# Optimization experiments

Measured on AMD Instinct MI355X. Metric: run time of the kernel, lower is better.

Reference implementation:

```python
import jax
import jax.numpy as jnp
from jax import lax

D_MODEL = 1024
BATCH = 8
SEQ = 8192
DEPTH = 4

GRID_W = 64
CTX_LEN = 256
N_MIXERS = 3
N_ATTN_LAYERS = (DEPTH + 2) // N_MIXERS
N_POOL_LAYERS = (DEPTH + 1) // N_MIXERS
N_RET_LAYERS = DEPTH // N_MIXERS

ATTN_HEADS = 16
ATTN_KV_HEADS = 4
ATTN_GROUP = ATTN_HEADS // ATTN_KV_HEADS
HEAD_DIM = D_MODEL // ATTN_HEADS
WINDOW = 128
ATTN_BLOCK = 128
ROPE_BASE = 10000.0
NEG_INF = -1e30

POOL_WINDOWS = (2, 4, 8, 16)
POOL_GROUPS = len(POOL_WINDOWS)
POOL_GROUP_DIM = D_MODEL // POOL_GROUPS

RET_HEADS = 4
RET_DK = D_MODEL // RET_HEADS
RET_DV = 2 * RET_DK
RET_CHUNK = 128
RET_BWD_OFFSET = 0.5

FFN_HIDDEN = ((8 * D_MODEL + 3 * 256 - 1) // (3 * 256)) * 256
NORM_EPS = 1e-6


def rmsnorm(x, gain=None):
    xf = x.astype(jnp.float32)
    y = xf * lax.rsqrt(jnp.mean(xf * xf, axis=-1, keepdims=True) + NORM_EPS)
    if gain is not None:
        y = y * gain.astype(jnp.float32)
    return y.astype(x.dtype)


def pre_norm(xs, gain, shift, scale):
    return rmsnorm(xs, gain) * (1 + scale) + shift


def apply_rotary(x, cos, sin):
    half = x.shape[-1] // 2
    shape = (1, x.shape[1]) + (1,) * (x.ndim - 3) + (half,)
    cos = cos.reshape(shape).astype(x.dtype)
    sin = sin.reshape(shape).astype(x.dtype)
    x1, x2 = x[..., :half], x[..., half:]
    return jnp.concatenate([x1 * cos - x2 * sin, x2 * cos + x1 * sin], axis=-1)


def axial_rotary_tables(n_tokens):
    rows = n_tokens // GRID_W
    row = jnp.repeat(jnp.arange(rows, dtype=jnp.float32), GRID_W)
    col = jnp.tile(jnp.arange(GRID_W, dtype=jnp.float32), rows)
    n_freq = HEAD_DIM // 4
    inv = ROPE_BASE ** (-jnp.arange(n_freq, dtype=jnp.float32) / n_freq)
    ang = jnp.concatenate([row[:, None] * inv, col[:, None] * inv], axis=-1)
    return jnp.cos(ang), jnp.sin(ang)


def retention_rotary_tables(n_tokens):
    inv = ROPE_BASE ** (-jnp.linspace(0.0, 1.0, RET_DK // 2, dtype=jnp.float32))
    ang = jnp.arange(n_tokens, dtype=jnp.float32)[:, None] * inv
    return jnp.cos(ang), jnp.sin(ang)


def softmax_with_sink(logits, sink):
    full = jnp.concatenate([logits, jnp.broadcast_to(sink, logits.shape[:-1] + (1,))], axis=-1)
    return jax.nn.softmax(full, axis=-1)[..., :-1]


def banded_window_attention(q, k, v, k_ctx, v_ctx, sink):
    B, T = q.shape[:2]
    n_blk = T // ATTN_BLOCK
    span = 3 * ATTN_BLOCK
    pad = ((0, 0), (ATTN_BLOCK, ATTN_BLOCK), (0, 0), (0, 0))
    kp = jnp.pad(k, pad)
    vp = jnp.pad(v, pad)
    offs = jnp.arange(span) - ATTN_BLOCK
    rel = offs[None, :] - jnp.arange(ATTN_BLOCK)[:, None]
    near = jnp.abs(rel) <= WINDOW
    q_blocks = jnp.moveaxis(q.reshape((B, n_blk, ATTN_BLOCK) + q.shape[2:]), 1, 0)

    def one_block(args):
        qb, i = args
        start = i * ATTN_BLOCK
        kb = lax.dynamic_slice_in_dim(kp, start, span, axis=1)
        vb = lax.dynamic_slice_in_dim(vp, start, span, axis=1)
        key_pos = start + offs
        valid = near & ((key_pos >= 0) & (key_pos < T))[None, :]
        s_loc = jnp.einsum('bqkgd,bskd->bkgqs', qb, kb).astype(jnp.float32)
        s_loc = jnp.where(valid, s_loc, NEG_INF)
        s_ctx = jnp.einsum('bqkgd,bskd->bkgqs', qb, k_ctx).astype(jnp.float32)
        p = softmax_with_sink(jnp.concatenate([s_loc, s_ctx], axis=-1), sink).astype(v.dtype)
        return (jnp.einsum('bkgqs,bskd->bqkgd', p[..., :span], vb)
                + jnp.einsum('bkgqs,bskd->bqkgd', p[..., span:], v_ctx))

    out = lax.map(one_block, (q_blocks, jnp.arange(n_blk)))
    return jnp.moveaxis(out, 0, 1).reshape(B, T, ATTN_HEADS * HEAD_DIM)


def attention_mixer(h_ctx, h_lat, w_qkv, w_o, q_gain, k_gain, sink, need_ctx_out):
    q_cols = ATTN_HEADS * HEAD_DIM
    scale = HEAD_DIM ** -0.5
    sink_logit = sink.astype(jnp.float32).reshape(ATTN_KV_HEADS, ATTN_GROUP, 1, 1)

    def heads_q(q):
        B, T, _ = q.shape
        return rmsnorm(q.reshape(B, T, ATTN_KV_HEADS, ATTN_GROUP, HEAD_DIM), q_gain) * scale

    def heads_kv(kv):
        B, T, _ = kv.shape
        k, v = jnp.split(kv, 2, axis=-1)
        return (rmsnorm(k.reshape(B, T, ATTN_KV_HEADS, HEAD_DIM), k_gain),
                v.reshape(B, T, ATTN_KV_HEADS, HEAD_DIM))

    B, T, _ = h_lat.shape
    cos, sin = axial_rotary_tables(T)
    qkv = h_lat @ w_qkv
    q_l = apply_rotary(heads_q(qkv[..., :q_cols]), cos, sin)
    k_l, v_l = heads_kv(qkv[..., q_cols:])
    k_l = apply_rotary(k_l, cos, sin)
    if need_ctx_out:
        qkv_c = h_ctx @ w_qkv
        q_c = heads_q(qkv_c[..., :q_cols])
        k_c, v_c = heads_kv(qkv_c[..., q_cols:])
    else:
        k_c, v_c = heads_kv(h_ctx @ w_qkv[:, q_cols:])
    y_l = banded_window_attention(q_l, k_l, v_l, k_c, v_c, sink_logit) @ w_o
    if not need_ctx_out:
        return None, y_l
    L = h_ctx.shape[1]
    s = jnp.einsum('bqkgd,bskd->bkgqs', q_c, k_c).astype(jnp.float32)
    p = softmax_with_sink(s, sink_logit).astype(v_c.dtype)
    y_c = jnp.einsum('bkgqs,bskd->bqkgd', p, v_c).reshape(B, L, q_cols) @ w_o
    return y_c, y_l


def window_means(h, window):
    T = h.shape[1]
    cs = jnp.pad(jnp.cumsum(h.astype(jnp.float32), axis=1), ((0, 0), (1, 0), (0, 0)))
    t = jnp.arange(T)
    lo = jnp.maximum(t - window // 2, 0)
    hi = jnp.minimum(t + window // 2, T)
    s = jnp.take(cs, hi, axis=1) - jnp.take(cs, lo, axis=1)
    return (s / (hi - lo).astype(jnp.float32)[None, :, None]).astype(h.dtype)


def pool_mixer(h, w_group, layer_scale):
    B, T, _ = h.shape
    groups = jnp.split(h, POOL_GROUPS, axis=-1)
    pooled = jnp.stack([window_means(g, w) - g for g, w in zip(groups, POOL_WINDOWS)], axis=2)
    y = jnp.einsum('btgc,gcd->btgd', pooled, w_group).reshape(B, T, D_MODEL)
    return y * layer_scale


def retention_chunked(q, k, v, log_g, state):
    B, T, H, _ = q.shape
    dv = v.shape[-1]
    n = T // RET_CHUNK

    def to_chunks(a):
        return jnp.moveaxis(a.reshape(B, n, RET_CHUNK, H, a.shape[-1]), 1, 0)

    pos = jnp.arange(RET_CHUNK, dtype=jnp.float32)
    diff = pos[:, None] - pos[None, :]
    intra = jnp.where(diff >= 0, jnp.exp(jnp.maximum(diff, 0.0)[None] * log_g[:, None, None]), 0.0)
    q_dec = jnp.exp((pos[:, None] + 1.0) * log_g[None, :])[None, :, :, None]
    k_dec = jnp.exp((RET_CHUNK - 1.0 - pos)[:, None] * log_g[None, :])[None, :, :, None]
    chunk_dec = jnp.exp(RET_CHUNK * log_g)[None, :, None, None]

    def step(s, blk):
        qc, kc, vc = blk
        scores = jnp.einsum('bihd,bjhd->bhij', qc, kc) * intra
        y = (jnp.einsum('bhij,bjhv->bihv', scores, vc)
             + jnp.einsum('bihd,bhdv->bihv', qc, s) * q_dec)
        s = s * chunk_dec + jnp.einsum('bjhd,bjhv->bhdv', kc * k_dec, vc)
        return s, y

    state, ys = lax.scan(step, state, (to_chunks(q), to_chunks(k), to_chunks(v)))
    return jnp.moveaxis(ys, 0, 1).reshape(B, T, H, dv), state


def retention_mixer(h_ctx, h_lat, w_in, w_o, need_ctx_out):
    hk = RET_HEADS * RET_DK
    hv = RET_HEADS * RET_DV
    qkv_cols = 2 * hk + hv
    heads = jnp.arange(RET_HEADS, dtype=jnp.float32)
    log_g_f = jnp.log1p(-jnp.exp2(-5.0 - heads))
    log_g_b = jnp.log1p(-jnp.exp2(-5.0 - RET_BWD_OFFSET - heads))

    def project_qkv(h, rotate):
        B, T, _ = h.shape
        qkv = h @ w_in[:, :qkv_cols]
        q = qkv[..., :hk].reshape(B, T, RET_HEADS, RET_DK)
        k = qkv[..., hk:2 * hk].reshape(B, T, RET_HEADS, RET_DK) * (RET_DK ** -0.5)
        v = qkv[..., 2 * hk:].reshape(B, T, RET_HEADS, RET_DV)
        if rotate:
            cos, sin = retention_rotary_tables(T)
            q = apply_rotary(q, cos, sin)
            k = apply_rotary(k, cos, sin)
        return q, k, v

    def combine(h, y_f, y_b):
        B, T, _ = h.shape
        g_f, g_b = jnp.split(h @ w_in[:, qkv_cols:], 2, axis=-1)
        y = (jax.nn.silu(g_f) * rmsnorm(y_f).reshape(B, T, hv).astype(h.dtype)
             + jax.nn.silu(g_b) * rmsnorm(y_b).reshape(B, T, hv).astype(h.dtype))
        return y @ w_o

    def flip(a):
        return jnp.flip(a, axis=1)

    B = h_lat.shape[0]
    zeros = jnp.zeros((B, RET_HEADS, RET_DK, RET_DV), jnp.float32)
    q_c, k_c, v_c = project_qkv(h_ctx, rotate=False)
    yc_f, s_f = retention_chunked(q_c, k_c, v_c, log_g_f, zeros)
    yc_b, s_b = retention_chunked(flip(q_c), flip(k_c), flip(v_c), log_g_b, zeros)
    q_l, k_l, v_l = project_qkv(h_lat, rotate=True)
    yl_f, _ = retention_chunked(q_l, k_l, v_l, log_g_f, s_f)
    yl_b, _ = retention_chunked(flip(q_l), flip(k_l), flip(v_l), log_g_b, s_b)
    y_l = combine(h_lat, yl_f, flip(yl_b))
    y_c = combine(h_ctx, yc_f, flip(yc_b)) if need_ctx_out else None
    return y_c, y_l


def swiglu(h, w_gate, w_up, w_down):
    return (jax.nn.silu(h @ w_gate) * (h @ w_up)) @ w_down


def setup_inputs(seed: int = 0) -> dict:
    key = jax.random.key(seed)
    ks = jax.random.split(key, 20)

    def nrm(k, shape, scale):
        return jax.random.normal(k, shape, jnp.float32) * scale

    qkv_cols = (ATTN_HEADS + 2 * ATTN_KV_HEADS) * HEAD_DIM
    ret_cols = 2 * RET_HEADS * RET_DK + 3 * RET_HEADS * RET_DV
    return {
        'x': nrm(ks[0], (BATCH, SEQ, D_MODEL), 1.0),
        'c': nrm(ks[1], (BATCH, D_MODEL), 1.0),
        'ctx': nrm(ks[2], (BATCH, CTX_LEN, D_MODEL), 1.0),
        'c_ctx': nrm(ks[3], (D_MODEL,), 1.0),
        'ada_w': nrm(ks[4], (DEPTH, D_MODEL, 6 * D_MODEL), 0.5 * D_MODEL ** -0.5),
        'ada_b': nrm(ks[5], (DEPTH, 6 * D_MODEL), 0.02),
        'norm_mix': 1.0 + nrm(ks[6], (DEPTH, D_MODEL), 0.1),
        'norm_ffn': 1.0 + nrm(ks[7], (DEPTH, D_MODEL), 0.1),
        'attn_w_qkv': nrm(ks[8], (N_ATTN_LAYERS, D_MODEL, qkv_cols), D_MODEL ** -0.5),
        'attn_w_o': nrm(ks[9], (N_ATTN_LAYERS, ATTN_HEADS * HEAD_DIM, D_MODEL), (ATTN_HEADS * HEAD_DIM) ** -0.5),
        'attn_q_norm': 1.0 + nrm(ks[10], (N_ATTN_LAYERS, HEAD_DIM), 0.1),
        'attn_k_norm': 1.0 + nrm(ks[11], (N_ATTN_LAYERS, HEAD_DIM), 0.1),
        'attn_sink': nrm(ks[12], (N_ATTN_LAYERS, ATTN_HEADS), 1.0),
        'pool_w': nrm(ks[13], (N_POOL_LAYERS, POOL_GROUPS, POOL_GROUP_DIM, POOL_GROUP_DIM), POOL_GROUP_DIM ** -0.5),
# ... rest of the reference not shown
```

## Files before the change

### kernel.hip

```cpp
#include <hip/hip_runtime.h>
#include <hip/hip_cooperative_groups.h>
#include <cstdio>
#include <cstdint>
namespace cg = cooperative_groups;

#define DI __device__ __forceinline__
#define LAS __attribute__((address_space(3)))
typedef unsigned short bf16_t;
typedef short bf16x8 __attribute__((ext_vector_type(8)));
typedef short s16x4 __attribute__((ext_vector_type(4)));
typedef float f32x4 __attribute__((ext_vector_type(4)));
typedef float f32x16 __attribute__((ext_vector_type(16)));
typedef unsigned u32x4 __attribute__((ext_vector_type(4)));
typedef unsigned u32x2 __attribute__((ext_vector_type(2)));
typedef float f32x2_t __attribute__((ext_vector_type(2)));
typedef __bf16 bf16x2_t __attribute__((ext_vector_type(2)));
typedef short v4i16_t __attribute__((ext_vector_type(4)));

DI unsigned pk2(float lo, float hi) { f32x2_t v = {lo, hi}; bf16x2_t b = __builtin_convertvector(v, bf16x2_t); return __builtin_bit_cast(unsigned, b); }
DI float bflo(unsigned w) { return __uint_as_float(w << 16); }
DI float bfhi(unsigned w) { return __uint_as_float(w & 0xffff0000u); }
DI float silu_f(float x) { return x * __builtin_amdgcn_rcpf(1.0f + __expf(-x)); }
DI int crow(int reg, int h) { return (reg & 3) + 8 * (reg >> 2) + 4 * h; }
DI float shx(float v, int m, int lane) { return __int_as_float(__builtin_amdgcn_ds_bpermute((lane ^ m) << 2, __float_as_int(v))); }
DI float wave_sum(float v, int lane) {
#pragma unroll
    for (int o = 1; o < 64; o <<= 1) v += shx(v, o, lane);
    return v;
}
DI int opaque_tid(int wid0) { int l; asm volatile("v_mbcnt_lo_u32_b32 %0, -1, 0\n\tv_mbcnt_hi_u32_b32 %0, -1, %0" : "=v"(l)); return wid0 * 64 + l; }
DI int opq(int v) { asm volatile("" : "+v"(v)); return v; }
#define MFMA32(a, b, c) __builtin_amdgcn_mfma_f32_32x32x16_bf16((a), (b), (c), 0, 0, 0)
DI s16x4 trd(const LAS unsigned char* p) { return __builtin_bit_cast(s16x4, __builtin_amdgcn_ds_read_tr16_b64_v4i16((LAS v4i16_t*)p)); }
DI bf16x8 cat8(s16x4 lo, s16x4 hi) { return __builtin_shufflevector(lo, hi, 0, 1, 2, 3, 4, 5, 6, 7); }
DI bf16x8 pack8(const f32x16& x, int s) {
    u32x4 p; p.x = pk2(x[8 * s], x[8 * s + 1]); p.y = pk2(x[8 * s + 2], x[8 * s + 3]); p.z = pk2(x[8 * s + 4], x[8 * s + 5]); p.w = pk2(x[8 * s + 6], x[8 * s + 7]);
    return __builtin_bit_cast(bf16x8, p);
}

constexpr int DM = 1024, NB = 8, SEQ = 8192, CTXL = 256, FFH = 2816;
constexpr int MLAT = NB * SEQ, MCTX = NB * CTXL, MTOT = MLAT + MCTX;
constexpr int NTILE_M = MTOT / 256;
constexpr int MODW = 6 * DM;
constexpr int MHALF = 4 * SEQ + 4 * CTXL;
constexpr float NEPS = 1e-6f;

constexpr size_t MiB = 1u << 20;
constexpr size_t WS_MOD = 0;
constexpr size_t WS_ROPEA = 1 * MiB;
constexpr size_t WS_ROPER = 3 * MiB;
constexpr size_t WS_XC = 11 * MiB;
constexpr size_t WS_SS = 19 * MiB;
constexpr size_t WS_WQKV = 36 * MiB;
constexpr size_t WS_WAO = 42 * MiB;
constexpr size_t WS_WP = 46 * MiB;
constexpr size_t WS_WIN = 47 * MiB;
constexpr size_t WS_WRO = 63 * MiB;
constexpr size_t WS_WGU = 67 * MiB;
constexpr size_t WS_WD = 111 * MiB;
constexpr size_t WS_H = 133 * MiB;
constexpr size_t WS_BIG = 265 * MiB;
constexpr size_t WS_QKV = WS_BIG;
constexpr size_t WS_AO = WS_BIG + 198 * MiB;
constexpr size_t WS_HID = WS_BIG;
constexpr size_t WS_POOLED = WS_BIG;
constexpr size_t WS_RQKV = WS_BIG;
constexpr size_t WS_YF = WS_BIG + 264 * MiB;
constexpr size_t WS_YB = WS_BIG + 396 * MiB;
constexpr size_t WS_Z = WS_BIG + 528 * MiB;
constexpr size_t WS_END = WS_BIG + 660 * MiB;

// ... 302 lines not shown
#pragma unroll
    for (int j = 0; j < 4; ++j) { const int n = (lane >> 3) + 8 * j; const LAS float* s = scr + (8 * c) * 33 + n;
        u32x4 o; o.x = pk2(s[0 * 33], s[1 * 33]); o.y = pk2(s[2 * 33], s[3 * 33]); o.z = pk2(s[4 * 33], s[5 * 33]); o.w = pk2(s[6 * 33], s[7 * 33]);
        *(u32x4*)(dst + (size_t)(drow0 + n) * ldd + k0 + 8 * c) = o; }
    asm volatile("s_waitcnt lgkmcnt(0)" ::: "memory");
}
DI int dst_row_of(int kind, int n0) {
    if (kind == 0) return n0;
    if (kind == 1) return (n0 & ~255) + 128 * ((n0 >> 5) & 1) + 32 * ((n0 >> 6) & 3);
    return 256 * (n0 >> 7) + (n0 & 127) + (kind == 3 ? 128 : 0);
}
DI void transpose_matrix(const float* W, int K, int ldw, int col_off, int ncols, bf16_t* dst, int ldd, int drow_off, int kind, LAS float* scr, int lane, int gw, int NGW, int& cnt) {
    const int nblk = ncols / 32, nitems = (K / 64) * nblk;
    int first = (gw - (cnt % NGW) + NGW) % NGW;
    for (int it = first; it < nitems; it += NGW) {
        const int kb = it / nblk, nb = it % nblk;
        transpose_item(W, ldw, 64 * kb, col_off + 32 * nb, dst, ldd, drow_off + dst_row_of(kind, 32 * nb), scr, lane);
    }
    cnt += nitems;
}

DI void prenorm_phase(const float* xl, const float* xc, const float* gain, const float* modl, int shi, int sci, bf16_t* H, int G, int bid, int wid0) {
    const int tid = opaque_tid(wid0), lane = tid & 63, gw = bid * 8 + __builtin_amdgcn_readfirstlane(tid >> 6), NGW = G * 8;
    for (int row = gw; row < MTOT; row += NGW) {
        const bool lat = row < MLAT; const int bb = lat ? (row >> 13) : 8;
        const float* src = lat ? xl + (size_t)row * DM : xc + (size_t)(row - MLAT) * DM;
        const float* mp = modl + bb * MODW;
        f32x4 v[4]; float s = 0.f;
#pragma unroll
        for (int j = 0; j < 4; ++j) { v[j] = *(const f32x4*)(src + 256 * j + 4 * lane); s += (v[j][0] * v[j][0] + v[j][1] * v[j][1]) + (v[j][2] * v[j][2] + v[j][3] * v[j][3]); }
        const float rstd = rsqrtf(wave_sum(s, lane) * (1.0f / DM) + NEPS);
#pragma unroll
        for (int j = 0; j < 4; ++j) {
            const int col = 256 * j + 4 * lane;
            const f32x4 g = *(const f32x4*)(gain + col), sc = *(const f32x4*)(mp + sci * DM + col), sh = *(const f32x4*)(mp + shi * DM + col);
            const f32x4 o = v[j] * rstd * g * (sc + 1.0f) + sh;
            u32x2 w; w.x = pk2(o[0], o[1]); w.y = pk2(o[2], o[3]);
            *(u32x2*)(H + (size_t)row * DM + col) = w;
        }
    }
}
DI void pool_phase(const bf16_t* H, bf16_t* P, int G, int bid, int wid0) {
    const int gtid = bid * 512 + opaque_tid(wid0), NT = G * 512;
    for (int it = gtid; it < MTOT * 128; it += NT) {
        const int row = it >> 7, c8 = (it & 127) * 8;
        const int grp = c8 >> 8, hw = 1 << grp;
        int t, T, rbase;
        if (row < MLAT) { t = row & (SEQ - 1); T = SEQ; rbase = row - t; } else { t = (row - MLAT) & (CTXL - 1); T = CTXL; rbase = row - t; }
        const int lo = t - hw < 0 ? 0 : t - hw, hi = t + hw > T ? T : t + hw;
        float a[8];
#pragma unroll
        for (int e = 0; e < 8; ++e) a[e] = 0.f;
        for (int tt = lo; tt < hi; ++tt) {
            const u32x4 w = *(const u32x4*)(H + (size_t)(rbase + tt) * DM + c8);
            a[0] += bflo(w.x); a[1] += bfhi(w.x); a[2] += bflo(w.y); a[3] += bfhi(w.y); a[4] += bflo(w.z); a[5] += bfhi(w.z); a[6] += bflo(w.w); a[7] += bfhi(w.w);
        }
        const float inv = 1.0f / (float)(hi - lo);
        const u32x4 w = *(const u32x4*)(H + (size_t)row * DM + c8);
        u32x4 o;
        o.x = pk2(a[0] * inv - bflo(w.x), a[1] * inv - bfhi(w.x)); o.y = pk2(a[2] * inv - bflo(w.y), a[3] * inv - bfhi(w.y));
        o.z = pk2(a[4] * inv - bflo(w.z), a[5] * inv - bfhi(w.z)); o.w = pk2(a[6] * inv - bflo(w.w), a[7] * inv - bfhi(w.w));
// ... 138 lines not shown
#pragma unroll
            for (int e = 0; e < 16; ++e) acc[e] = 0.f;
#pragma unroll
            for (int jt = 0; jt < 4; ++jt) {
                const bool need = dir == 0 ? (jt <= it) : (jt >= it);
                if (need) {
#pragma unroll
                    for (int s2 = 0; s2 < 2; ++s2) {
                        const LAS unsigned char* vp = lds + (jt * 32 + 16 * s2 + 4 * hh + q4) * RI_PITCH + (vt * 32 + 16 * blk) * 2 + 8 * p4;
                        acc = MFMA32(cat8(trd(vp), trd(vp + 8 * RI_PITCH)), pf[jt][s2], acc);
                    }
                }
            }
#pragma unroll
            for (int g4 = 0; g4 < 4; ++g4) {
                u32x2 w; w.x = pk2(acc[4 * g4], acc[4 * g4 + 1]); w.y = pk2(acc[4 * g4 + 2], acc[4 * g4 + 3]);
                *(u32x2*)(Y + vt * 32 + 8 * g4 + 4 * hh) = w;
            }
        }
    }
}

constexpr int RS_KS = 0, RS_KP = 528, RS_VS = 128 * 528, RS_VP = 144, RS_ST = RS_VS + 128 * 144, RS_SP = 528;
DI void ret_scan_phase(LAS unsigned char* lds, const bf16_t* RQKV, bf16_t* YF, bf16_t* YB, float* SS, int G, int bid, int wid0) {
    const int tid = opaque_tid(wid0), lane = tid & 63, wid = __builtin_amdgcn_readfirstlane(tid >> 6);
    const int r = lane & 31, hh = lane >> 5, i16 = lane & 15, q4 = i16 >> 2, p4 = i16 & 3, blk = (lane >> 4) & 1;
    const int vta = wid >> 2, ita = wid & 3;
    for (int item = bid; item < 256; item += G) {
        const int sl = item & 7, dir = (item >> 3) & 1, h = (item >> 4) & 3, b4 = item >> 6;
        bf16_t* Y = dir ? YB : YF;
        const float l2g = ret_log2g(h, dir);
        f32x16 S[2];
#pragma unroll
        for (int e = 0; e < 16; ++e) { S[0][e] = 0.f; S[1][e] = 0.f; }
        __syncthreads();
        for (int i = tid; i < 64 * RS_SP / 4; i += 512) *(LAS unsigned*)(lds + RS_ST + 4 * i) = 0u;
        const float cdec = exp2f(l2g * 128.0f);
        for (int step = 0; step < 66; ++step) {
            int ch;
            if (dir == 0) ch = step < 2 ? 64 + step : step - 2; else ch = step < 2 ? 65 - step : 65 - step;
            const size_t lrow0 = ch < 64 ? (size_t)(b4 * SEQ + ch * 128) : (size_t)(4 * SEQ + b4 * CTXL + (ch - 64) * 128);
#pragma unroll
            for (int i = 0; i < 8; ++i) {
                const int p = tid + 512 * i, row = p >> 5, c16 = p & 31;
                *(LAS u32x4*)(lds + RS_KS + row * RS_KP + c16 * 16) = *(const u32x4*)(RQKV + (lrow0 + row) * 4096 + 1024 + h * 256 + c16 * 8);
            }
#pragma unroll
            for (int i = 0; i < 2; ++i) {
                const int p = tid + 512 * i, row = p >> 3, c16 = p & 7;
                const u32x4 w = *(const u32x4*)(RQKV + (lrow0 + row) * 4096 + 2048 + h * 512 + sl * 64 + c16 * 8);
                const float kd = exp2f(l2g * (float)(dir ? row : 127 - row));
                u32x4 o; o.x = pk2(bflo(w.x) * kd, bfhi(w.x) * kd); o.y = pk2(bflo(w.y) * kd, bfhi(w.y) * kd); o.z = pk2(bflo(w.z) * kd, bfhi(w.z) * kd); o.w = pk2(bflo(w.w) * kd, bfhi(w.w) * kd);
                *(LAS u32x4*)(lds + RS_VS + row * RS_VP + c16 * 16) = o;
            }
            __syncthreads();
            {
                f32x16 acc;
#pragma unroll
                for (int e = 0; e < 16; ++e) acc[e] = 0.f;
                const bf16_t* qp = RQKV + (lrow0 + ita * 32 + r) * 4096 + h * 256 + 8 * hh;
                const LAS unsigned char* sp = lds + RS_ST + (vta * 32 + r) * RS_SP + 16 * hh;
#pragma unroll
                for (int s = 0; s < 16; ++s) acc = MFMA32(*(const LAS bf16x8*)(sp + 32 * s), *(const bf16x8*)(qp + 16 * s), acc);
                const int i = ita * 32 + r;
                const float qd = exp2f(l2g * (float)(dir ? 128 - i : i + 1));
                bf16_t* yp = Y + (lrow0 + i) * 2048 + h * 512 + sl * 64 + vta * 32 + 4 * hh;
                float ssq = 0.f;
#pragma unroll
                for (int g4 = 0; g4 < 4; ++g4) {
                    const u32x2 yi = *(const u32x2*)(yp + 8 * g4);
                    const float y0 = acc[4 * g4] * qd + bflo(yi.x), y1 = acc[4 * g4 + 1] * qd + bfhi(yi.x), y2 = acc[4 * g4 + 2] * qd + bflo(yi.y), y3 = acc[4 * g4 + 3] * qd + bfhi(yi.y);
                    ssq += (y0 * y0 + y1 * y1) + (y2 * y2 + y3 * y3);
                    u32x2 w; w.x = pk2(y0, y1); w.y = pk2(y2, y3);
                    *(u32x2*)(yp + 8 * g4) = w;
                }
                ssq += shx(ssq, 32, lane);
                if (hh == 0) SS[(((lrow0 + i) * 4 + h) * 2 + dir) * 16 + sl * 2 + vta] = ssq;
            }
            {
#pragma unroll
                for (int e = 0; e < 16; ++e) { S[0][e] *= cdec; S[1][e] *= cdec; }
#pragma unroll
                for (int s = 0; s < 8; ++s) {
                    const LAS unsigned char* kp = lds + RS_KS + (16 * s + 8 * hh + q4) * RS_KP + (wid * 32 + 16 * blk) * 2 + 8 * p4;
                    const bf16x8 ka = cat8(trd(kp), trd(kp + 4 * RS_KP));
#pragma unroll
                    for (int vt = 0; vt < 2; ++vt) {
                        const LAS unsigned char* vp = lds + RS_VS + (16 * s + 8 * hh + q4) * RS_VP + (vt * 32 + 16 * blk) * 2 + 8 * p4;
                        S[vt] = MFMA32(ka, cat8(trd(vp), trd(vp + 4 * RS_VP)), S[vt]);
                    }
                }
            }
            __syncthreads();
#pragma unroll
            for (int vt = 0; vt < 2; ++vt)
#pragma unroll
                for (int g4 = 0; g4 < 4; ++g4) {
                    u32x2 w; w.x = pk2(S[vt][4 * g4], S[vt][4 * g4 + 1]); w.y = pk2(S[vt][4 * g4 + 2], S[vt][4 * g4 + 3]);
                    *(LAS u32x2*)(lds + RS_ST + (vt * 32 + r) * RS_SP + (wid * 32 + 8 * g4 + 4 * hh) * 2) = w;
                }
        }
    }
}

__global__ void __launch_bounds__(512) fwd_megakernel(Params P) {
    extern __shared__ __attribute__((aligned(16))) unsigned char lds_raw[];
    LAS unsigned char* lds = (LAS unsigned char*)lds_raw;
    cg::grid_group grid = cg::this_grid();
    const int G = gridDim.x, bid = blockIdx.x;
    const int wid0 = __builtin_amdgcn_readfirstlane(threadIdx.x >> 6);
    unsigned char* ws = P.ws;
#define MOD ((float*)(ws + WS_MOD))
#define ROPEA_C ((float*)(ws + WS_ROPEA))
#define ROPEA_S (ROPEA_C + SEQ * 32)
#define ROPER_C ((float*)(ws + WS_ROPER))
#define ROPER_S (ROPER_C + SEQ * 128)
#define XC ((float*)(ws + WS_XC))
#define SS ((float*)(ws + WS_SS))
#define WQKV ((bf16_t*)(ws + WS_WQKV))
#define WAO ((bf16_t*)(ws + WS_WAO))
#define WP ((bf16_t*)(ws + WS_WP))
#define WIN ((bf16_t*)(ws + WS_WIN))
#define WRO ((bf16_t*)(ws + WS_WRO))
#define WGU ((bf16_t*)(ws + WS_WGU))
#define WD ((bf16_t*)(ws + WS_WD))
#define H ((bf16_t*)(ws + WS_H))
#define QKV ((bf16_t*)(ws + WS_QKV))
#define AO ((bf16_t*)(ws + WS_AO))
#define HID ((bf16_t*)(ws + WS_HID))
#define POOLED ((bf16_t*)(ws + WS_POOLED))
#define RQKV ((bf16_t*)(ws + WS_RQKV))
#define YF ((bf16_t*)(ws + WS_YF))
#define YB ((bf16_t*)(ws + WS_YB))
#define Z ((bf16_t*)(ws + WS_Z))
#ifndef SKIP_PRO
    {
        const int tid = opaque_tid(wid0), lane = tid & 63, wid = __builtin_amdgcn_readfirstlane(tid >> 6);
        const int gw = bid * 8 + wid, NGW = G * 8, gtid = bid * 512 + tid, NT = G * 512;
        LAS float* sc = (LAS float*)lds;
        for (int blk = bid; blk < 48; blk += G) {
            __syncthreads();
            for (int i = tid; i < 9 * DM; i += 512) { const int bb = i >> 10, k = i & 1023; const float v = bb < 8 ? P.c[bb * DM + k] : P.c_ctx[k]; sc[i] = silu_f(v); }
            __syncthreads();
            const int idx = blk * 512 + tid, l = idx / MODW, n = idx % MODW;
            const float* w = P.ada_w + (size_t)l * DM * MODW + n;
            float a[9];
#pragma unroll
            for (int bb = 0; bb < 9; ++bb) a[bb] = 0.f;
#pragma unroll 4
            for (int k = 0; k < DM; ++k) {
                const float wv = w[(size_t)k * MODW];
#pragma unroll
                for (int bb = 0; bb < 9; ++bb) a[bb] += sc[bb * DM + k] * wv;
            }
            const float bv = P.ada_b[l * MODW + n];
#pragma unroll
            for (int bb = 0; bb < 9; ++bb) MOD[(l * 9 + bb) * MODW + n] = a[bb] + bv;
        }
        __syncthreads();
// ... 3 lines not shown
            ROPEA_C[i] = cosf(ang); ROPEA_S[i] = sinf(ang);
        }
        for (int i = gtid; i < SEQ * 128; i += NT) {
            const int t = i >> 7, j = i & 127;
            const float inv = powf(10000.0f, -((float)j / 127.0f)); const float ang = (float)t * inv;
            ROPER_C[i] = cosf(ang); ROPER_S[i] = sinf(ang);
        }
        LAS float* scr = (LAS float*)(lds + 40960 + wid * 8704);
        int cnt = 0;
        for (int s = 0; s < 2; ++s) {
            transpose_matrix(P.attn_w_qkv + (size_t)s * DM * 1536, DM, 1536, 0, 1536, WQKV + (size_t)s * 1536 * DM, DM, 0, 1, scr, lane, gw, NGW, cnt);
            transpose_matrix(P.attn_w_o + (size_t)s * DM * DM, DM, DM, 0, DM, WAO + (size_t)s * DM * DM, DM, 0, 0, scr, lane, gw, NGW, cnt);
        }
        for (int g = 0; g < 4; ++g) transpose_matrix(P.pool_w + (size_t)g * 256 * 256, 256, 256, 0, 256, WP, 256, g * 256, 0, scr, lane, gw, NGW, cnt);
        transpose_matrix(P.ret_w_in, DM, 8192, 0, 4096, WIN, DM, 0, 0, scr, lane, gw, NGW, cnt);
        transpose_matrix(P.ret_w_in, DM, 8192, 4096, 2048, WIN, DM, 4096, 2, scr, lane, gw, NGW, cnt);
        transpose_matrix(P.ret_w_in, DM, 8192, 6144, 2048, WIN, DM, 4096, 3, scr, lane, gw, NGW, cnt);
        transpose_matrix(P.ret_w_o, 2048, DM, 0, DM, WRO, 2048, 0, 0, scr, lane, gw, NGW, cnt);
        for (int l = 0; l < 4; ++l) {
            transpose_matrix(P.ffn_w_gate + (size_t)l * DM * FFH, DM, FFH, 0, FFH, WGU + (size_t)l * 5632 * DM, DM, 0, 2, scr, lane, gw, NGW, cnt);
            transpose_matrix(P.ffn_w_up + (size_t)l * DM * FFH, DM, FFH, 0, FFH, WGU + (size_t)l * 5632 * DM, DM, 0, 3, scr, lane, gw, NGW, cnt);
            transpose_matrix(P.ffn_w_down + (size_t)l * FFH * DM, FFH, DM, 0, DM, WD + (size_t)l * DM * FFH, FFH, 0, 0, scr, lane, gw, NGW, cnt);
        }
    }
#endif
    grid.sync();

    const float* bl = P.x; const float* bc = P.ctx;
#pragma unroll 1
    for (int layer = 0; layer < 4; ++layer) {
        const int kind = layer % 3, slot = layer / 3;
        const float* modl = MOD + (size_t)layer * 9 * MODW;
#ifndef SKIP_EW
        prenorm_phase(bl, bc, P.norm_mix + layer * DM, modl, 0, 1, H, G, bid, wid0);
#endif
        grid.sync();
        if (kind == 0) {
            {
                pg8::Gemm g{H, WQKV + (size_t)slot * 1536 * DM, DM, DM, DM, 0, 0}; pg8::Sched S; S.init(NTILE_M, 6, G, bid, NTILE_M, 0, 0);
                pg8::EpiAttnQKV E{QKV, P.attn_q_norm + slot * 64, P.attn_k_norm + slot * 64, ROPEA_C, ROPEA_S};

#ifndef SKIP_G_QKV
                pg8::gemm_phase(lds, g, S, E, wid0);
#endif

            }
            grid.sync();

#ifndef SKIP_ATTN
            attn_phase(lds, QKV, AO, P.attn_sink + slot * 16, layer < 3, G, bid, wid0);
#endif

            grid.sync();
            {
                pg8::Gemm g{AO, WAO + (size_t)slot * DM * DM, DM, DM, DM, 0, 0}; pg8::Sched S; S.init(NTILE_M, 4, G, bid, NTILE_M, 0, 0);
                pg8::EpiResid E{bl, bc, P.out, XC, modl + 2 * DM, nullptr};

#ifndef SKIP_G_AO
                pg8::gemm_phase(lds, g, S, E, wid0);
#endif

            }
        } else if (kind == 1) {
#ifndef SKIP_EW
            pool_phase(H, POOLED, G, bid, wid0);
#endif
            grid.sync();
            {
                pg8::Gemm g{POOLED, WP, DM, 256, 256, 0, 1}; pg8::Sched S; S.init(NTILE_M, 4, G, bid, NTILE_M, 0, 0);
                pg8::EpiResid E{bl, bc, P.out, XC, modl + 2 * DM, P.pool_scale + slot * DM};

#ifndef SKIP_G_POOL
                pg8::gemm_phase(lds, g, S, E, wid0);
#endif

            }
        } else {
            for (int hb = 0; hb < 2; ++hb) {
                const int s0b = hb * 128, s1b = 256 + hb * 4;
                {
                    pg8::Gemm g{H, WIN, DM, DM, DM, 0, 0}; pg8::Sched S; S.init(132, 16, G, bid, 128, s0b, s1b);
                    pg8::EpiRetQKV E{RQKV, ROPER_C, ROPER_S};

#ifndef SKIP_G_RQKV
                pg8::gemm_phase(lds, g, S, E, wid0);
#endif

                }
                grid.sync();

#ifndef SKIP_RI
                ret_intra_phase(lds, RQKV, YF, YB, G, bid, wid0);
#endif

                grid.sync();

#ifndef SKIP_RS
                ret_scan_phase(lds, RQKV, YF, YB, SS, G, bid, wid0);
#endif

                grid.sync();
                {
                    pg8::Gemm g{H, WIN + (size_t)4096 * DM, DM, DM, DM, 0, 0}; pg8::Sched S; S.init(132, 16, G, bid, 128, s0b, s1b);
                    pg8::EpiRetGate E{YF, YB, SS, Z};

#ifndef SKIP_G_RGATE
                pg8::gemm_phase(lds, g, S, E, wid0);
#endif

                }
                grid.sync();
                {
                    pg8::Gemm g{Z, WRO, 2048, 2048, 2048, 1, 0}; pg8::Sched S; S.init(132, 4, G, bid, 128, s0b, s1b);
                    pg8::EpiResid E{bl, bc, P.out, XC, modl + 2 * DM, nullptr};

#ifndef SKIP_G_RWO
                pg8::gemm_phase(lds, g, S, E, wid0);
#endif

                }
                if (hb == 0) grid.sync();
            }
        }
        grid.sync();
        bl = P.out; bc = XC;
#ifndef SKIP_EW
        prenorm_phase(bl, bc, P.norm_ffn + layer * DM, modl, 3, 4, H, G, bid, wid0);
#endif
        grid.sync();
        {
            pg8::Gemm g{H, WGU + (size_t)layer * 5632 * DM, DM, DM, DM, 0, 0}; pg8::Sched S; S.init(NTILE_M, 22, G, bid, NTILE_M, 0, 0);
            pg8::EpiSwiGLU E{HID};

#ifndef SKIP_G_GU
                pg8::gemm_phase(lds, g, S, E, wid0);
#endif

        }
        grid.sync();
        {
            pg8::Gemm g{HID, WD + (size_t)layer * DM * FFH, FFH, FFH, FFH, 0, 0}; pg8::Sched S; S.init(NTILE_M, 4, G, bid, NTILE_M, 0, 0);
            pg8::EpiResid E{bl, bc, P.out, XC, modl + 5 * DM, nullptr};

#ifndef SKIP_G_DOWN
                pg8::gemm_phase(lds, g, S, E, wid0);
#endif

        }
        grid.sync();
    }
}

extern "C" void kernel_launch(void* const* d_in, const int* in_sizes, int n_in, void* d_out, int out_size, void* d_ws, size_t ws_size, hipStream_t stream) {
    static int grid_blocks = 0;
    if (grid_blocks == 0) {
        if (n_in != 20 || ws_size < WS_END) { fprintf(stderr, "kernel_launch: unexpected inputs (n_in %d, ws %zu)\n", n_in, ws_size); grid_blocks = -1; return; }
        int dev = 0, cus = 0, per_cu = 0;
        hipGetDevice(&dev);
        hipDeviceGetAttribute(&cus, hipDeviceAttributeMultiprocessorCount, dev);
        if (hipFuncSetAttribute((const void*)fwd_megakernel, hipFuncAttributeMaxDynamicSharedMemorySize, LDS_BYTES) != hipSuccess) { fprintf(stderr, "kernel_launch: hipFuncSetAttribute failed\n"); grid_blocks = -1; return; }
        if (hipOccupancyMaxActiveBlocksPerMultiprocessor(&per_cu, (const void*)fwd_megakernel, 512, LDS_BYTES) != hipSuccess || per_cu < 1) { fprintf(stderr, "kernel_launch: occupancy query failed (%d)\n", per_cu); per_cu = 1; (void)hipGetLastError(); }
        grid_blocks = cus * per_cu;
    }
    if (grid_blocks < 0) return;
    Params p{};
    p.x = (const float*)d_in[0]; p.c = (const float*)d_in[1]; p.ctx = (const float*)d_in[2]; p.c_ctx = (const float*)d_in[3]; p.ada_w = (const float*)d_in[4]; p.ada_b = (const float*)d_in[5];
    p.norm_mix = (const float*)d_in[6]; p.norm_ffn = (const float*)d_in[7]; p.attn_w_qkv = (const float*)d_in[8]; p.attn_w_o = (const float*)d_in[9]; p.attn_q_norm = (const float*)d_in[10];
    p.attn_k_norm = (const float*)d_in[11]; p.attn_sink = (const float*)d_in[12]; p.pool_w = (const float*)d_in[13]; p.pool_scale = (const float*)d_in[14]; p.ret_w_in = (const float*)d_in[15];
    p.ret_w_o = (const float*)d_in[16]; p.ffn_w_gate = (const float*)d_in[17]; p.ffn_w_up = (const float*)d_in[18]; p.ffn_w_down = (const float*)d_in[19];
    p.out = (float*)d_out; p.ws = (unsigned char*)d_ws;
    void* args[] = {&p};
    hipError_t e = hipLaunchCooperativeKernel((const void*)fwd_megakernel, dim3(grid_blocks), dim3(512), args, LDS_BYTES, stream);
    if (e != hipSuccess) fprintf(stderr, "cooperative launch failed: %s (grid %d)\n", hipGetErrorString(e), grid_blocks);
}
```

Baseline: 12.07 ms.

## Add hierarchical XCD grid barrier, prefetch retention scan chunks, batch prenorm rows

Replaces most cooperative grid.sync calls with a custom two-level barrier: blocks first sync within their XCD through atomic counters in workspace, then one block per XCD syncs globally. The workspace counters are cleared by a memset before each launch. The retention scan now prefetches the next chunk's K/V into registers during the current step, reorders the inter-chunk state update relative to the query readout, and remaps work items by XCD. Prenorm processes four rows per wave and interleaves their reductions. It also adds REPEAT profiling scaffolding, set to one iteration by default. The hand-written barrier adds correctness risk through its spin timeouts and memory ordering, and the register prefetch raises register pressure.

```diff
diff --git a/kernel.hip b/kernel.hip
--- a/kernel.hip
+++ b/kernel.hip
@@ -30,6 +30,7 @@
 }
 DI int opaque_tid(int wid0) { int l; asm volatile("v_mbcnt_lo_u32_b32 %0, -1, 0\n\tv_mbcnt_hi_u32_b32 %0, -1, %0" : "=v"(l)); return wid0 * 64 + l; }
 DI int opq(int v) { asm volatile("" : "+v"(v)); return v; }
+#define LDS_BARRIER() do { asm volatile("s_waitcnt lgkmcnt(0)" ::: "memory"); __builtin_amdgcn_s_barrier(); asm volatile("" ::: "memory"); } while (0)
 #define MFMA32(a, b, c) __builtin_amdgcn_mfma_f32_32x32x16_bf16((a), (b), (c), 0, 0, 0)
 DI s16x4 trd(const LAS unsigned char* p) { return __builtin_bit_cast(s16x4, __builtin_amdgcn_ds_read_tr16_b64_v4i16((LAS v4i16_t*)p)); }
 DI bf16x8 cat8(s16x4 lo, s16x4 hi) { return __builtin_shufflevector(lo, hi, 0, 1, 2, 3, 4, 5, 6, 7); }
@@ -47,6 +48,7 @@
 
 constexpr size_t MiB = 1u << 20;
 constexpr size_t WS_MOD = 0;
+constexpr size_t WS_CTL = 896 * 1024;
 constexpr size_t WS_ROPEA = 1 * MiB;
 constexpr size_t WS_ROPER = 3 * MiB;
 constexpr size_t WS_XC = 11 * MiB;
@@ -395,21 +397,38 @@
 
 DI void prenorm_phase(const float* xl, const float* xc, const float* gain, const float* modl, int shi, int sci, bf16_t* H, int G, int bid, int wid0) {
     const int tid = opaque_tid(wid0), lane = tid & 63, gw = bid * 8 + __builtin_amdgcn_readfirstlane(tid >> 6), NGW = G * 8;
-    for (int row = gw; row < MTOT; row += NGW) {
-        const bool lat = row < MLAT; const int bb = lat ? (row >> 13) : 8;
-        const float* src = lat ? xl + (size_t)row * DM : xc + (size_t)(row - MLAT) * DM;
+    constexpr int RW = 4;
+    for (int row0 = gw * RW; row0 < MTOT; row0 += NGW * RW) {
+        const bool lat = row0 < MLAT; const int bb = lat ? (row0 >> 13) : 8;
+        const float* src = lat ? xl + (size_t)row0 * DM : xc + (size_t)(row0 - MLAT) * DM;
         const float* mp = modl + bb * MODW;
-        f32x4 v[4]; float s = 0.f;
-#pragma unroll
-        for (int j = 0; j < 4; ++j) { v[j] = *(const f32x4*)(src + 256 * j + 4 * lane); s += (v[j][0] * v[j][0] + v[j][1] * v[j][1]) + (v[j][2] * v[j][2] + v[j][3] * v[j][3]); }
-        const float rstd = rsqrtf(wave_sum(s, lane) * (1.0f / DM) + NEPS);
+        f32x4 v[RW][4]; float s[RW];
+#pragma unroll
+        for (int q = 0; q < RW; ++q) {
+            s[q] = 0.f;
+#pragma unroll
+            for (int j = 0; j < 4; ++j) v[q][j] = *(const f32x4*)(src + (size_t)q * DM + 256 * j + 4 * lane);
+        }
+#pragma unroll
+        for (int q = 0; q < RW; ++q)
+#pragma unroll
+            for (int j = 0; j < 4; ++j) s[q] += (v[q][j][0] * v[q][j][0] + v[q][j][1] * v[q][j][1]) + (v[q][j][2] * v[q][j][2] + v[q][j][3] * v[q][j][3]);
+#pragma unroll
+        for (int o = 1; o < 64; o <<= 1)
+#pragma unroll
+            for (int q = 0; q < RW; ++q) s[q] += shx(s[q], o, lane);
 #pragma unroll
         for (int j = 0; j < 4; ++j) {
             const int col = 256 * j + 4 * lane;
             const f32x4 g = *(const f32x4*)(gain + col), sc = *(const f32x4*)(mp + sci * DM + col), sh = *(const f32x4*)(mp + shi * DM + col);
-            const f32x4 o = v[j] * rstd * g * (sc + 1.0f) + sh;
-            u32x2 w; w.x = pk2(o[0], o[1]); w.y = pk2(o[2], o[3]);
-            *(u32x2*)(H + (size_t)row * DM + col) = w;
+            const f32x4 gs = g * (sc + 1.0f);
+#pragma unroll
+            for (int q = 0; q < RW; ++q) {
+                const float rstd = rsqrtf(s[q] * (1.0f / DM) + NEPS);
+                const f32x4 o = v[q][j] * rstd * gs + sh;
+                u32x2 w; w.x = pk2(o[0], o[1]); w.y = pk2(o[2], o[3]);
+                *(u32x2*)(H + (size_t)(row0 + q) * DM + col) = w;
+            }
         }
     }
 }
@@ -594,11 +613,17 @@
 }
 
 constexpr int RS_KS = 0, RS_KP = 528, RS_VS = 128 * 528, RS_VP = 144, RS_ST = RS_VS + 128 * 144, RS_SP = 528;
+DI size_t rs_row0(int step, int dir, int b4) {
+    const int ch = dir == 0 ? (step < 2 ? 64 + step : step - 2) : 65 - step;
+    return ch < 64 ? (size_t)(b4 * SEQ + ch * 128) : (size_t)(4 * SEQ + b4 * CTXL + (ch - 64) * 128);
+}
 DI void ret_scan_phase(LAS unsigned char* lds, const bf16_t* RQKV, bf16_t* YF, bf16_t* YB, float* SS, int G, int bid, int wid0) {
     const int tid = opaque_tid(wid0), lane = tid & 63, wid = __builtin_amdgcn_readfirstlane(tid >> 6);
     const int r = lane & 31, hh = lane >> 5, i16 = lane & 15, q4 = i16 >> 2, p4 = i16 & 3, blk = (lane >> 4) & 1;
     const int vta = wid >> 2, ita = wid & 3;
-    for (int item = bid; item < 256; item += G) {
+    for (int item0 = bid; item0 < 256; item0 += G) {
+        int item = item0;
+        if (G == 256) { const int xcd = item0 & 7, idx = item0 >> 3; item = ((xcd * 4 + (idx >> 3)) << 3) | (idx & 7); }
         const int sl = item & 7, dir = (item >> 3) & 1, h = (item >> 4) & 3, b4 = item >> 6;
         bf16_t* Y = dir ? YB : YF;
         const float l2g = ret_log2g(h, dir);
@@ -608,47 +633,46 @@
         __syncthreads();
         for (int i = tid; i < 64 * RS_SP / 4; i += 512) *(LAS unsigned*)(lds + RS_ST + 4 * i) = 0u;
         const float cdec = exp2f(l2g * 128.0f);
+        const int krow = tid >> 5, kc16 = tid & 31, vrow = tid >> 3, vc16 = tid & 7;
+        u32x4 kreg[8], vreg[2];
+        {
+            const size_t l0 = rs_row0(0, dir, b4);
+#pragma unroll
+            for (int i = 0; i < 8; ++i) kreg[i] = *(const u32x4*)(RQKV + (l0 + krow + 16 * i) * 4096 + 1024 + h * 256 + kc16 * 8);
+#pragma unroll
+            for (int i = 0; i < 2; ++i) vreg[i] = *(const u32x4*)(RQKV + (l0 + vrow + 64 * i) * 4096 + 2048 + h * 512 + sl * 64 + vc16 * 8);
+        }
+#pragma unroll 1
         for (int step = 0; step < 66; ++step) {
-            int ch;
-            if (dir == 0) ch = step < 2 ? 64 + step : step - 2; else ch = step < 2 ? 65 - step : 65 - step;
-            const size_t lrow0 = ch < 64 ? (size_t)(b4 * SEQ + ch * 128) : (size_t)(4 * SEQ + b4 * CTXL + (ch - 64) * 128);
-#pragma unroll
-            for (int i = 0; i < 8; ++i) {
-                const int p = tid + 512 * i, row = p >> 5, c16 = p & 31;
-                *(LAS u32x4*)(lds + RS_KS + row * RS_KP + c16 * 16) = *(const u32x4*)(RQKV + (lrow0 + row) * 4096 + 1024 + h * 256 + c16 * 8);
-            }
+            const size_t lrow0 = rs_row0(step, dir, b4);
+#pragma unroll
+            for (int i = 0; i < 8; ++i) *(LAS u32x4*)(lds + RS_KS + (krow + 16 * i) * RS_KP + kc16 * 16) = kreg[i];
 #pragma unroll
             for (int i = 0; i < 2; ++i) {
-                const int p = tid + 512 * i, row = p >> 3, c16 = p & 7;
-                const u32x4 w = *(const u32x4*)(RQKV + (lrow0 + row) * 4096 + 2048 + h * 512 + sl * 64 + c16 * 8);
+                const int row = vrow + 64 * i; const u32x4 w = vreg[i];
                 const float kd = exp2f(l2g * (float)(dir ? row : 127 - row));
                 u32x4 o; o.x = pk2(bflo(w.x) * kd, bfhi(w.x) * kd); o.y = pk2(bflo(w.y) * kd, bfhi(w.y) * kd); o.z = pk2(bflo(w.z) * kd, bfhi(w.z) * kd); o.w = pk2(bflo(w.w) * kd, bfhi(w.w) * kd);
-                *(LAS u32x4*)(lds + RS_VS + row * RS_VP + c16 * 16) = o;
-            }
-            __syncthreads();
+                *(LAS u32x4*)(lds + RS_VS + row * RS_VP + vc16 * 16) = o;
+            }
+            const int i = ita * 32 + r;
+            bf16x8 qf[16];
             {
-                f32x16 acc;
-#pragma unroll
-                for (int e = 0; e < 16; ++e) acc[e] = 0.f;
-                const bf16_t* qp = RQKV + (lrow0 + ita * 32 + r) * 4096 + h * 256 + 8 * hh;
-                const LAS unsigned char* sp = lds + RS_ST + (vta * 32 + r) * RS_SP + 16 * hh;
-#pragma unroll
-                for (int s = 0; s < 16; ++s) acc = MFMA32(*(const LAS bf16x8*)(sp + 32 * s), *(const bf16x8*)(qp + 16 * s), acc);
-                const int i = ita * 32 + r;
-                const float qd = exp2f(l2g * (float)(dir ? 128 - i : i + 1));
-                bf16_t* yp = Y + (lrow0 + i) * 2048 + h * 512 + sl * 64 + vta * 32 + 4 * hh;
-                float ssq = 0.f;
-#pragma unroll
-                for (int g4 = 0; g4 < 4; ++g4) {
-                    const u32x2 yi = *(const u32x2*)(yp + 8 * g4);
-                    const float y0 = acc[4 * g4] * qd + bflo(yi.x), y1 = acc[4 * g4 + 1] * qd + bfhi(yi.x), y2 = acc[4 * g4 + 2] * qd + bflo(yi.y), y3 = acc[4 * g4 + 3] * qd + bfhi(yi.y);
-                    ssq += (y0 * y0 + y1 * y1) + (y2 * y2 + y3 * y3);
-                    u32x2 w; w.x = pk2(y0, y1); w.y = pk2(y2, y3);
-                    *(u32x2*)(yp + 8 * g4) = w;
-                }
-                ssq += shx(ssq, 32, lane);
-                if (hh == 0) SS[(((lrow0 + i) * 4 + h) * 2 + dir) * 16 + sl * 2 + vta] = ssq;
-            }
+                const bf16_t* qp = RQKV + (lrow0 + i) * 4096 + h * 256 + 8 * hh;
+#pragma unroll
+                for (int s = 0; s < 16; ++s) qf[s] = *(const bf16x8*)(qp + 16 * s);
+            }
+            bf16_t* yp = Y + (lrow0 + i) * 2048 + h * 512 + sl * 64 + vta * 32 + 4 * hh;
+            u32x2 yi[4];
+#pragma unroll
+            for (int g4 = 0; g4 < 4; ++g4) yi[g4] = *(const u32x2*)(yp + 8 * g4);
+            if (step + 1 < 66) {
+                const size_t l1 = rs_row0(step + 1, dir, b4);
+#pragma unroll
+                for (int i2 = 0; i2 < 8; ++i2) kreg[i2] = *(const u32x4*)(RQKV + (l1 + krow + 16 * i2) * 4096 + 1024 + h * 256 + kc16 * 8);
+#pragma unroll
+                for (int i2 = 0; i2 < 2; ++i2) vreg[i2] = *(const u32x4*)(RQKV + (l1 + vrow + 64 * i2) * 4096 + 2048 + h * 512 + sl * 64 + vc16 * 8);
+            }
+            LDS_BARRIER();
             {
 #pragma unroll
                 for (int e = 0; e < 16; ++e) { S[0][e] *= cdec; S[1][e] *= cdec; }
@@ -663,7 +687,26 @@
                     }
                 }
             }
-            __syncthreads();
+            {
+                f32x16 acc;
+#pragma unroll
+                for (int e = 0; e < 16; ++e) acc[e] = 0.f;
+                const LAS unsigned char* sp = lds + RS_ST + (vta * 32 + r) * RS_SP + 16 * hh;
+#pragma unroll
+                for (int s = 0; s < 16; ++s) acc = MFMA32(*(const LAS bf16x8*)(sp + 32 * s), qf[s], acc);
+                const float qd = exp2f(l2g * (float)(dir ? 128 - i : i + 1));
+                float ssq = 0.f;
+#pragma unroll
+                for (int g4 = 0; g4 < 4; ++g4) {
+                    const float y0 = acc[4 * g4] * qd + bflo(yi[g4].x), y1 = acc[4 * g4 + 1] * qd + bfhi(yi[g4].x), y2 = acc[4 * g4 + 2] * qd + bflo(yi[g4].y), y3 = acc[4 * g4 + 3] * qd + bfhi(yi[g4].y);
+                    ssq += (y0 * y0 + y1 * y1) + (y2 * y2 + y3 * y3);
+                    u32x2 w; w.x = pk2(y0, y1); w.y = pk2(y2, y3);
+                    *(u32x2*)(yp + 8 * g4) = w;
+                }
+                ssq += shx(ssq, 32, lane);
+                if (hh == 0) SS[(((lrow0 + i) * 4 + h) * 2 + dir) * 16 + sl * 2 + vta] = ssq;
+            }
+            LDS_BARRIER();
 #pragma unroll
             for (int vt = 0; vt < 2; ++vt)
 #pragma unroll
@@ -675,12 +718,89 @@
     }
 }
 
+#define XB_TMO      128
+#define XB_XCNT(j)  (256  + 64 * (j))
+#define XB_XSUB(j)  (1280 + 64 * (j))
+#define XB_XGEN(j)  (2304 + 64 * (j))
+#define XB_TOP      3328
+#define XB_TOPGEN   3392
+#define XCD_BAR_WORDS 3456
+#define XB_SPIN_CAP (1u << 18)
+DI unsigned xb_ld(unsigned* p)              { return __hip_atomic_load(p, __ATOMIC_RELAXED, __HIP_MEMORY_SCOPE_AGENT); }
+DI unsigned xb_add(unsigned* p, unsigned v) { return __hip_atomic_fetch_add(p, v, __ATOMIC_RELAXED, __HIP_MEMORY_SCOPE_AGENT); }
+DI unsigned xb_xcc_id() { return (unsigned)__builtin_amdgcn_s_getreg((3 << 11) | 20) & 0xFu; }
+#define XB_SPIN(cond, bar) do { unsigned _sp = 0; while (cond) { __builtin_amdgcn_s_sleep(1); \
+    if ((++_sp & 255u) == 0u) { if (xb_ld(&(bar)[XB_TMO])) break; if (_sp > XB_SPIN_CAP) { atomicAdd(&(bar)[XB_TMO], 1u); break; } } } } while (0)
+struct XcdBarrier { unsigned* bar; unsigned x; volatile LAS unsigned* st; };
+DI XcdBarrier xcd_barrier_post(unsigned* bar, volatile LAS unsigned* st) {
+    XcdBarrier b; b.bar = bar; b.x = xb_xcc_id(); b.st = st;
+    if (threadIdx.x == 0) (void)xb_add(&bar[XB_XCNT(b.x)], 1u);
+    return b;
+}
+DI void xcd_barrier_complete(unsigned* bar, unsigned x, unsigned& nloc, unsigned& nx) {
+    const unsigned G = gridDim.x * gridDim.y * gridDim.z;
+    unsigned sum, cnt, mine, sp = 0u;
+    for (;;) {
+        sum = 0u; cnt = 0u; mine = 0u;
+#pragma unroll
+        for (unsigned j = 0; j < 16; ++j) { const unsigned c = xb_ld(&bar[XB_XCNT(j)]); sum += c; cnt += (c > 0u) ? 1u : 0u; mine = (j == x) ? c : mine; }
+        if (sum == G) break;
+        __builtin_amdgcn_s_sleep(1);
+        if ((++sp & 255u) == 0u) { if (xb_ld(&bar[XB_TMO])) break; if (sp > XB_SPIN_CAP) { atomicAdd(&bar[XB_TMO], 1u); break; } }
+    }
+    nloc = mine > 0u ? mine : 1u; nx = cnt > 0u ? cnt : 1u;
+}
+DI void xcd_barrier(const XcdBarrier& b) {
+    asm volatile("s_waitcnt vmcnt(0)" ::: "memory");
+    __syncthreads();
+    if (threadIdx.x == 0) {
+        unsigned* bar = b.bar;
+        __builtin_amdgcn_s_waitcnt(0);
+        unsigned nloc = b.st[0], nx = b.st[1];
+        if (nloc == 0u) { xcd_barrier_complete(bar, b.x, nloc, nx); b.st[0] = nloc; b.st[1] = nx; }
+        const unsigned old = xb_add(&bar[XB_XSUB(b.x)], 1u);
+        const unsigned gen = old / nloc;
+        if (old + 1u == (gen + 1u) * nloc) {
+            __builtin_amdgcn_fence(__ATOMIC_RELEASE, "agent");
+            asm volatile("s_waitcnt vmcnt(0)" ::: "memory");
+            const unsigned og = xb_add(&bar[XB_TOP], 1u);
+            const unsigned tg = og / nx;
+            if (og + 1u == (tg + 1u) * nx) xb_add(&bar[XB_TOPGEN], 1u);
+            else XB_SPIN(xb_ld(&bar[XB_TOPGEN]) == tg, bar);
+            __builtin_amdgcn_fence(__ATOMIC_ACQUIRE, "agent");
+            xb_add(&bar[XB_XGEN(b.x)], 1u);
+            asm volatile("s_waitcnt vmcnt(0)" ::: "memory");
+        } else {
+            XB_SPIN(xb_ld(&bar[XB_XGEN(b.x)]) == gen, bar);
+            __builtin_amdgcn_fence(__ATOMIC_ACQUIRE, "agent");
+            asm volatile("s_waitcnt vmcnt(0)" ::: "memory");
+        }
+    }
+    __syncthreads();
+}
+
+#define REP_PRO 1
+#define REP_NORM 1
+#define REP_GQKV 1
+#define REP_ATTN 1
+#define REP_GRQKV 1
+#define REP_RIRS 1
+#define REP_RI 1
+#define REP_GGU 1
+#define REP_SYNC 0
+#define REPEAT(n) _Pragma("unroll 1") for (int rep_ = 0; rep_ < (n); ++rep_)
+#define REPEAT2(n) _Pragma("unroll 1") for (int rep2_ = 0; rep2_ < (n); ++rep2_)
 __global__ void __launch_bounds__(512) fwd_megakernel(Params P) {
     extern __shared__ __attribute__((aligned(16))) unsigned char lds_raw[];
     LAS unsigned char* lds = (LAS unsigned char*)lds_raw;
     cg::grid_group grid = cg::this_grid();
     const int G = gridDim.x, bid = blockIdx.x;
     const int wid0 = __builtin_amdgcn_readfirstlane(threadIdx.x >> 6);
+    volatile LAS unsigned* bst = (volatile LAS unsigned*)(lds + LDS_BYTES - 16);
+    if (threadIdx.x < 4) bst[threadIdx.x] = 0u;
+    __syncthreads();
+    const XcdBarrier xbar = xcd_barrier_post((unsigned*)(P.ws + WS_CTL), bst);
+#define GSYNC() xcd_barrier(xbar)
     unsigned char* ws = P.ws;
 #define MOD ((float*)(ws + WS_MOD))
 #define ROPEA_C ((float*)(ws + WS_ROPEA))
@@ -705,8 +825,7 @@
 #define YF ((bf16_t*)(ws + WS_YF))
 #define YB ((bf16_t*)(ws + WS_YB))
 #define Z ((bf16_t*)(ws + WS_Z))
-#ifndef SKIP_PRO
-    {
+    REPEAT(REP_PRO) {
         const int tid = opaque_tid(wid0), lane = tid & 63, wid = __builtin_amdgcn_readfirstlane(tid >> 6);
         const int gw = bid * 8 + wid, NGW = G * 8, gtid = bid * 512 + tid, NT = G * 512;
         LAS float* sc = (LAS float*)lds;
@@ -756,132 +875,80 @@
             transpose_matrix(P.ffn_w_up + (size_t)l * DM * FFH, DM, FFH, 0, FFH, WGU + (size_t)l * 5632 * DM, DM, 0, 3, scr, lane, gw, NGW, cnt);
             transpose_matrix(P.ffn_w_down + (size_t)l * FFH * DM, FFH, DM, 0, DM, WD + (size_t)l * DM * FFH, FFH, 0, 0, scr, lane, gw, NGW, cnt);
         }
-    }
-#endif
-    grid.sync();
+        grid.sync();
+    }
 
     const float* bl = P.x; const float* bc = P.ctx;
 #pragma unroll 1
     for (int layer = 0; layer < 4; ++layer) {
         const int kind = layer % 3, slot = layer / 3;
         const float* modl = MOD + (size_t)layer * 9 * MODW;
-#ifndef SKIP_EW
-        prenorm_phase(bl, bc, P.norm_mix + layer * DM, modl, 0, 1, H, G, bid, wid0);
-#endif
-        grid.sync();
+        REPEAT(REP_NORM) { prenorm_phase(bl, bc, P.norm_mix + layer * DM, modl, 0, 1, H, G, bid, wid0); GSYNC(); }
         if (kind == 0) {
-            {
+            REPEAT(REP_GQKV) {
                 pg8::Gemm g{H, WQKV + (size_t)slot * 1536 * DM, DM, DM, DM, 0, 0}; pg8::Sched S; S.init(NTILE_M, 6, G, bid, NTILE_M, 0, 0);
                 pg8::EpiAttnQKV E{QKV, P.attn_q_norm + slot * 64, P.attn_k_norm + slot * 64, ROPEA_C, ROPEA_S};
-
-#ifndef SKIP_G_QKV
                 pg8::gemm_phase(lds, g, S, E, wid0);
-#endif
-
-            }
-            grid.sync();
-
-#ifndef SKIP_ATTN
-            attn_phase(lds, QKV, AO, P.attn_sink + slot * 16, layer < 3, G, bid, wid0);
-#endif
-
-            grid.sync();
+                GSYNC();
+            }
+            REPEAT(REP_ATTN) { attn_phase(lds, QKV, AO, P.attn_sink + slot * 16, layer < 3, G, bid, wid0); GSYNC(); }
             {
                 pg8::Gemm g{AO, WAO + (size_t)slot * DM * DM, DM, DM, DM, 0, 0}; pg8::Sched S; S.init(NTILE_M, 4, G, bid, NTILE_M, 0, 0);
                 pg8::EpiResid E{bl, bc, P.out, XC, modl + 2 * DM, nullptr};
-
-#ifndef SKIP_G_AO
                 pg8::gemm_phase(lds, g, S, E, wid0);
-#endif
-
             }
         } else if (kind == 1) {
-#ifndef SKIP_EW
-            pool_phase(H, POOLED, G, bid, wid0);
-#endif
-            grid.sync();
+            REPEAT(REP_NORM) { pool_phase(H, POOLED, G, bid, wid0); GSYNC(); }
             {
                 pg8::Gemm g{POOLED, WP, DM, 256, 256, 0, 1}; pg8::Sched S; S.init(NTILE_M, 4, G, bid, NTILE_M, 0, 0);
                 pg8::EpiResid E{bl, bc, P.out, XC, modl + 2 * DM, P.pool_scale + slot * DM};
-
-#ifndef SKIP_G_POOL
                 pg8::gemm_phase(lds, g, S, E, wid0);
-#endif
-
             }
         } else {
+#pragma unroll 1
             for (int hb = 0; hb < 2; ++hb) {
                 const int s0b = hb * 128, s1b = 256 + hb * 4;
-                {
+                REPEAT(REP_GRQKV) {
                     pg8::Gemm g{H, WIN, DM, DM, DM, 0, 0}; pg8::Sched S; S.init(132, 16, G, bid, 128, s0b, s1b);
                     pg8::EpiRetQKV E{RQKV, ROPER_C, ROPER_S};
-
-#ifndef SKIP_G_RQKV
-                pg8::gemm_phase(lds, g, S, E, wid0);
-#endif
-
-                }
-                grid.sync();
-
-#ifndef SKIP_RI
-                ret_intra_phase(lds, RQKV, YF, YB, G, bid, wid0);
-#endif
-
-                grid.sync();
-
-#ifndef SKIP_RS
-                ret_scan_phase(lds, RQKV, YF, YB, SS, G, bid, wid0);
-#endif
-
-                grid.sync();
+                    pg8::gemm_phase(lds, g, S, E, wid0);
+                    GSYNC();
+                }
+                REPEAT(REP_RIRS) {
+                    REPEAT2(REP_RI) { ret_intra_phase(lds, RQKV, YF, YB, G, bid, wid0); GSYNC(); }
+                    ret_scan_phase(lds, RQKV, YF, YB, SS, G, bid, wid0);
+                    GSYNC();
+                }
                 {
                     pg8::Gemm g{H, WIN + (size_t)4096 * DM, DM, DM, DM, 0, 0}; pg8::Sched S; S.init(132, 16, G, bid, 128, s0b, s1b);
                     pg8::EpiRetGate E{YF, YB, SS, Z};
-
-#ifndef SKIP_G_RGATE
-                pg8::gemm_phase(lds, g, S, E, wid0);
-#endif
-
-                }
-                grid.sync();
+                    pg8::gemm_phase(lds, g, S, E, wid0);
+                }
+                GSYNC();
                 {
                     pg8::Gemm g{Z, WRO, 2048, 2048, 2048, 1, 0}; pg8::Sched S; S.init(132, 4, G, bid, 128, s0b, s1b);
                     pg8::EpiResid E{bl, bc, P.out, XC, modl + 2 * DM, nullptr};
-
-#ifndef SKIP_G_RWO
-                pg8::gemm_phase(lds, g, S, E, wid0);
-#endif
-
-                }
-                if (hb == 0) grid.sync();
-            }
-        }
-        grid.sync();
+                    pg8::gemm_phase(lds, g, S, E, wid0);
+                }
+                if (hb == 0) GSYNC();
+            }
+        }
+        GSYNC();
         bl = P.out; bc = XC;
-#ifndef SKIP_EW
-        prenorm_phase(bl, bc, P.norm_ffn + layer * DM, modl, 3, 4, H, G, bid, wid0);
-#endif
-        grid.sync();
-        {
+        REPEAT(REP_NORM) { prenorm_phase(bl, bc, P.norm_ffn + layer * DM, modl, 3, 4, H, G, bid, wid0); GSYNC(); }
+        REPEAT(REP_GGU) {
             pg8::Gemm g{H, WGU + (size_t)layer * 5632 * DM, DM, DM, DM, 0, 0}; pg8::Sched S; S.init(NTILE_M, 22, G, bid, NTILE_M, 0, 0);
             pg8::EpiSwiGLU E{HID};
-
-#ifndef SKIP_G_GU
-                pg8::gemm_phase(lds, g, S, E, wid0);
-#endif
-
-        }
-        grid.sync();
+            pg8::gemm_phase(lds, g, S, E, wid0);
+            GSYNC();
+        }
         {
             pg8::Gemm g{HID, WD + (size_t)layer * DM * FFH, FFH, FFH, FFH, 0, 0}; pg8::Sched S; S.init(NTILE_M, 4, G, bid, NTILE_M, 0, 0);
             pg8::EpiResid E{bl, bc, P.out, XC, modl + 5 * DM, nullptr};
-
-#ifndef SKIP_G_DOWN
-                pg8::gemm_phase(lds, g, S, E, wid0);
-#endif
-
-        }
-        grid.sync();
+            pg8::gemm_phase(lds, g, S, E, wid0);
+        }
+        GSYNC();
+        REPEAT(REP_SYNC) GSYNC();
     }
 }
 
@@ -903,6 +970,7 @@
     p.attn_k_norm = (const float*)d_in[11]; p.attn_sink = (const float*)d_in[12]; p.pool_w = (const float*)d_in[13]; p.pool_scale = (const float*)d_in[14]; p.ret_w_in = (const float*)d_in[15];
     p.ret_w_o = (const float*)d_in[16]; p.ffn_w_gate = (const float*)d_in[17]; p.ffn_w_up = (const float*)d_in[18]; p.ffn_w_down = (const float*)d_in[19];
     p.out = (float*)d_out; p.ws = (unsigned char*)d_ws;
+    if (hipMemsetAsync((char*)d_ws + WS_CTL, 0, 16384, stream) != hipSuccess) { fprintf(stderr, "kernel_launch: memset failed\n"); return; }
     void* args[] = {&p};
     hipError_t e = hipLaunchCooperativeKernel((const void*)fwd_megakernel, dim3(grid_blocks), dim3(512), args, LDS_BYTES, stream);
     if (e != hipSuccess) fprintf(stderr, "cooperative launch failed: %s (grid %d)\n", hipGetErrorString(e), grid_blocks);
```

Result: faster. 10.83 ms (-10.3%).
